# Performance work log

Measured on AMD Instinct MI355X. Metric: run time of the kernel, lower is better.

Reference implementation:

```python
"""Hybrid diffusion / flow-matching backbone block over latent tokens (2 trunk layers).

Inputs:
  x     (BATCH, SEQ, D_MODEL)      noisy latent tokens on a grid of width GRID_W (row = t // GRID_W, col = t % GRID_W)
  c     (BATCH, D_MODEL)           per-sample conditioning vector (timestep + pooled condition)
  ctx   (BATCH, CTX_LEN, D_MODEL)  context tokens, processed as an un-noised prefix by the same layer weights
  c_ctx (D_MODEL,)                 learned constant conditioning vector used for the context tokens
  plus all layer parameters.
Output:
  (BATCH, SEQ, D_MODEL) latent stream after the final RMSNorm.

Layer pattern: even layers = [GQA (qk-RMSNorm, 2-D axial rotary) || 2-D neighbourhood attention]
as parallel head groups of one combined input projection and one output projection; odd layers =
Fourier (2-D DFT, real part) token mixing over 4 channel groups + linear map. Every layer ends with a
gated ConvFFN (depthwise width-3 conv between up-projection and SiLU gate). adaLN shift/scale/gate
modulate every sub-layer; RMSNorm pre-norm; plain residual adds.
"""
import jax, jax.numpy as jnp
from jax import lax

D_MODEL = 1024
BATCH = 4
SEQ = 4096
DEPTH = 2

GRID_W = 64
CTX_LEN = 256
HEAD_DIM_A = 128
HEADS_A = D_MODEL // (2 * HEAD_DIM_A)
KV_HEADS_A = HEADS_A // 2
GROUP_A = HEADS_A // KV_HEADS_A
HEAD_DIM_B = 64
HEADS_B = D_MODEL // (2 * HEAD_DIM_B)
NA_MAX_ROWS = 8
NA_WIN_COLS = 16
Q_BLOCK = 128
FOURIER_GROUPS = 4
D_FF = 2816
CONV_W = 3
ROPE_THETA = 10000.0
ROPE_PAIRS_AXIS = HEAD_DIM_A // 4
EPS = 1e-6
QA_COLS = HEADS_A * HEAD_DIM_A
KA_COLS = KV_HEADS_A * HEAD_DIM_A
B_COLS = HEADS_B * HEAD_DIM_B
Q_COLS = QA_COLS + B_COLS
IN_COLS = Q_COLS + 2 * KA_COLS + 2 * B_COLS
MIX_WIDTH = QA_COLS + B_COLS


def rmsnorm(x, g):
    xf = x.astype(jnp.float32)
    y = xf * lax.rsqrt(jnp.mean(xf * xf, axis=-1, keepdims=True) + EPS)
    return (y * g.astype(jnp.float32)).astype(x.dtype)


def adaln(vec, w, b):
    m = jax.nn.silu(vec) @ w + b
    return jnp.split(m[..., None, :], 6, axis=-1)


def modulate(h, shift, scale):
    return h * (1.0 + scale) + shift


def heads(t, n):
    return t.reshape(*t.shape[:-1], n, -1)


def axial_rope(length):
    t = jnp.arange(length)
    row = (t // GRID_W).astype(jnp.float32)
    col = (t % GRID_W).astype(jnp.float32)
    freqs = ROPE_THETA ** (-jnp.arange(ROPE_PAIRS_AXIS, dtype=jnp.float32) / ROPE_PAIRS_AXIS)
    ang = jnp.concatenate([row[:, None] * freqs, col[:, None] * freqs], axis=-1)
    return jnp.cos(ang)[:, None, :], jnp.sin(ang)[:, None, :]


def apply_rope(x, cos, sin):
    xf = x.astype(jnp.float32).reshape(*x.shape[:-1], -1, 2)
    x0, x1 = xf[..., 0], xf[..., 1]
    out = jnp.stack([x0 * cos - x1 * sin, x0 * sin + x1 * cos], axis=-1)
    return out.reshape(x.shape).astype(x.dtype)


def attend(q, k, v):
    s = jnp.einsum('bqkgd,bskd->bkgqs', q, k).astype(jnp.float32)
    p = jax.nn.softmax(s, axis=-1).astype(v.dtype)
    o = jnp.einsum('bkgqs,bskd->bqkgd', p, v)
    return o.reshape(*o.shape[:2], -1)


def gqa_blocks(q, k, v):
    bn, length = q.shape[:2]
    nb = length // Q_BLOCK
    qb = q.reshape(bn, nb, Q_BLOCK, KV_HEADS_A, GROUP_A, HEAD_DIM_A).transpose(1, 0, 2, 3, 4, 5)
    o = lax.map(lambda qi: attend(qi, k, v), qb)
    return o.transpose(1, 0, 2, 3).reshape(bn, length, -1)


def neighbourhood_attention(q, k, v, ck, cv, rpb):
    bn, length, nh, hd = q.shape
    rows = length // GRID_W
    wr = min(NA_MAX_ROWS, rows)
    grid = lambda t: t.reshape(bn, rows, GRID_W, nh, hd)
    kg, vg = grid(k), grid(v)
    r = jnp.arange(rows)
    col = jnp.arange(GRID_W)
    row_start = jnp.clip(r - wr // 2, 0, rows - wr)
    col_idx = (jnp.clip(col - NA_WIN_COLS // 2, 0, GRID_W - NA_WIN_COLS)[:, None]
               + jnp.arange(NA_WIN_COLS))
    row_off = row_start[:, None] + jnp.arange(wr) - r[:, None] + NA_MAX_ROWS - 1
    col_off = col_idx - col[:, None] + NA_WIN_COLS - 1
    n_win = wr * NA_WIN_COLS

    def row_block(args):
        q_r, r0, off_r = args
        kw = lax.dynamic_slice_in_dim(kg, r0, wr, axis=1)[:, :, col_idx]
        vw = lax.dynamic_slice_in_dim(vg, r0, wr, axis=1)[:, :, col_idx]
        bias = rpb[:, off_r][:, :, col_off].transpose(0, 2, 1, 3)
        s_win = jnp.einsum('bchd,bicjhd->bhcij', q_r, kw).astype(jnp.float32) + bias.astype(jnp.float32)
        s_ctx = jnp.einsum('bchd,bshd->bhcs', q_r, ck).astype(jnp.float32)
        s = jnp.concatenate([s_win.reshape(bn, nh, GRID_W, n_win), s_ctx], axis=-1)
        p = jax.nn.softmax(s, axis=-1).astype(v.dtype)
        p_win = p[..., :n_win].reshape(bn, nh, GRID_W, wr, NA_WIN_COLS)
        o = (jnp.einsum('bhcij,bicjhd->bchd', p_win, vw)
             + jnp.einsum('bhcs,bshd->bchd', p[..., n_win:], cv))
        return o.reshape(bn, GRID_W, nh * hd)

    o = lax.map(row_block, (grid(q).transpose(1, 0, 2, 3, 4), row_start, row_off))
    return o.transpose(1, 0, 2, 3).reshape(bn, length, nh * hd)


def attention_mixer(h, hc, w_in, w_out, q_g, k_g, rpb, ctx_out):
    bn, length, _ = h.shape
    kv_splits = [KA_COLS, 2 * KA_COLS, 2 * KA_COLS + B_COLS]
    qa, qb, ka, va, kb, vb = jnp.split(h @ w_in, [QA_COLS, Q_COLS] + [Q_COLS + s for s in kv_splits], axis=-1)
    cka, cva, ckb, cvb = jnp.split(hc @ w_in[:, Q_COLS:], kv_splits, axis=-1)
    scale_a = HEAD_DIM_A ** -0.5
    scale_b = HEAD_DIM_B ** -0.5
    cos, sin = axial_rope(length)
    qa = apply_rope(rmsnorm(heads(qa, HEADS_A), q_g), cos, sin) * scale_a
    ka = apply_rope(rmsnorm(heads(ka, KV_HEADS_A), k_g), cos, sin)
    cka = rmsnorm(heads(cka, KV_HEADS_A), k_g)
    cva = heads(cva, KV_HEADS_A)
    oa = gqa_blocks(qa, jnp.concatenate([ka, cka], axis=1),
                    jnp.concatenate([heads(va, KV_HEADS_A), cva], axis=1))
    ckb = heads(ckb, HEADS_B)
    cvb = heads(cvb, HEADS_B)
    ob = neighbourhood_attention(heads(qb, HEADS_B) * scale_b, heads(kb, HEADS_B), heads(vb, HEADS_B),
                                 ckb, cvb, rpb)
    y = jnp.concatenate([oa, ob], axis=-1) @ w_out
    if not ctx_out:
        return y, None
    cq = hc @ w_in[:, :Q_COLS]
    cqa, cqb = jnp.split(cq, [QA_COLS], axis=-1)
    cqa = (rmsnorm(heads(cqa, HEADS_A), q_g) * scale_a).reshape(*hc.shape[:2], KV_HEADS_A, GROUP_A, HEAD_DIM_A)
    coa = attend(cqa, cka, cva)
    cqb = (heads(cqb, HEADS_B) * scale_b)[:, :, :, None, :]
    cob = attend(cqb.reshape(*hc.shape[:2], HEADS_B, 1, HEAD_DIM_B), ckb, cvb)
    yc = jnp.concatenate([coa, cob], axis=-1) @ w_out
    return y, yc


def fourier_mixer(h, w_out):
    bn, length, d = h.shape
    hg = h.astype(jnp.float32).reshape(bn, length, FOURIER_GROUPS, d // FOURIER_GROUPS)
    y = jnp.fft.fft2(hg, axes=(1, 3), norm='ortho').real
    return y.reshape(bn, length, d).astype(h.dtype) @ w_out


def conv_ffn(h, w_up, conv_w, conv_b, w_down):
    u = h @ w_up
    up = jnp.pad(u, ((0, 0), (1, 1), (0, 0)))
    u = up[:, :-2] * conv_w[0] + up[:, 1:-1] * conv_w[1] + up[:, 2:] * conv_w[2] + conv_b
    g, val = jnp.split(u, 2, axis=-1)
    return (jax.nn.silu(g) * val) @ w_down


def setup_inputs(seed: int = 0) -> dict:
    key = jax.random.key(seed)
    ks = jax.random.split(key, 20)
    n_even = (DEPTH + 1) // 2
    n_odd = DEPTH // 2
    nrm = lambda k, shape, s: jax.random.normal(k, shape, jnp.float32) * s
    return {
        "x": nrm(ks[0], (BATCH, SEQ, D_MODEL), 1.0),
        "c": nrm(ks[1], (BATCH, D_MODEL), 1.0),
        "ctx": nrm(ks[2], (BATCH, CTX_LEN, D_MODEL), 1.0),
        "c_ctx": nrm(ks[3], (D_MODEL,), 1.0),
        "mod_w": nrm(ks[4], (DEPTH, D_MODEL, 6 * D_MODEL), 0.5 * D_MODEL ** -0.5),
        "mod_b": nrm(ks[5], (DEPTH, 6 * D_MODEL), 0.02),
        "norm1_g": 1.0 + nrm(ks[6], (DEPTH, D_MODEL), 0.02),
        "norm2_g": 1.0 + nrm(ks[7], (DEPTH, D_MODEL), 0.02),
        "attn_w_in": nrm(ks[8], (n_even, D_MODEL, IN_COLS), D_MODEL ** -0.5),
        "attn_w_out": nrm(ks[9], (n_even, MIX_WIDTH, D_MODEL), MIX_WIDTH ** -0.5),
        "q_norm_g": 1.0 + nrm(ks[10], (n_even, HEAD_DIM_A), 0.02),
        "k_norm_g": 1.0 + nrm(ks[11], (n_even, HEAD_DIM_A), 0.02),
        "na_rpb": nrm(ks[12], (n_even, HEADS_B, 2 * NA_MAX_ROWS - 1, 2 * NA_WIN_COLS - 1), 0.1),
        "fourier_w_out": nrm(ks[13], (n_odd, D_MODEL, D_MODEL), D_MODEL ** -0.5),
        "ffn_w_up": nrm(ks[14], (DEPTH, D_MODEL, 2 * D_FF), D_MODEL ** -0.5),
        "ffn_conv_w": nrm(ks[15], (DEPTH, CONV_W, 2 * D_FF), CONV_W ** -0.5),
        "ffn_conv_b": nrm(ks[16], (DEPTH, 2 * D_FF), 0.02),
        "ffn_w_down": nrm(ks[17], (DEPTH, D_FF, D_MODEL), D_FF ** -0.5),
        "final_g": 1.0 + nrm(ks[18], (D_MODEL,), 0.02),
    }


def reference(x, c, ctx, c_ctx, mod_w, mod_b, norm1_g, norm2_g, attn_w_in, attn_w_out, q_norm_g,
              k_norm_g, na_rpb, fourier_w_out, ffn_w_up, ffn_conv_w, ffn_conv_b, ffn_w_down, final_g):
    for i in range(DEPTH):
        ctx_live = any(j % 2 == 0 for j in range(i + 1, DEPTH))
        sh1, sc1, g1, sh2, sc2, g2 = adaln(c, mod_w[i], mod_b[i])
        h = modulate(rmsnorm(x, norm1_g[i]), sh1, sc1)
        need_hc = (i % 2 == 0) or ctx_live
        if need_hc:
            csh1, csc1, cg1, csh2, csc2, cg2 = adaln(c_ctx, mod_w[i], mod_b[i])
            hc = modulate(rmsnorm(ctx, norm1_g[i]), csh1, csc1)
        if i % 2 == 0:
            e = i // 2
            y, yc = attention_mixer(h, hc, attn_w_in[e], attn_w_out[e], q_norm_g[e], k_norm_g[e],
                                    na_rpb[e], ctx_live)
        else:
            y = fourier_mixer(h, fourier_w_out[i // 2])
            yc = fourier_mixer(hc, fourier_w_out[i // 2]) if ctx_live else None
        x = x + g1 * y
        x = x + g2 * conv_ffn(modulate(rmsnorm(x, norm2_g[i]), sh2, sc2),
                              ffn_w_up[i], ffn_conv_w[i], ffn_conv_b[i], ffn_w_down[i])
        if ctx_live:
            ctx = ctx + cg1 * yc
            ctx = ctx + cg2 * conv_ffn(modulate(rmsnorm(ctx, norm2_g[i]), csh2, csc2),
                                       ffn_w_up[i], ffn_conv_w[i], ffn_conv_b[i], ffn_w_down[i])
    return rmsnorm(x, final_g)
```

## Files before the change

### kernel.hip

```cpp
#include <hip/hip_runtime.h>
#include <hip/hip_cooperative_groups.h>
#include <cstdio>
#include <cstdint>
namespace cg = cooperative_groups;

#define LAS __attribute__((address_space(3)))
typedef unsigned short bf16_t;
typedef short bf16x8 __attribute__((ext_vector_type(8)));
typedef short s16x4 __attribute__((ext_vector_type(4)));
typedef short v4i16_t __attribute__((ext_vector_type(4)));
typedef float f32x4 __attribute__((ext_vector_type(4)));
typedef float f32x8 __attribute__((ext_vector_type(8)));
typedef float f32x16 __attribute__((ext_vector_type(16)));
typedef unsigned u32x4 __attribute__((ext_vector_type(4)));
typedef unsigned u32x2 __attribute__((ext_vector_type(2)));

#ifndef SECMASK
#define SECMASK 0xFFFF
#endif
#define SEC(k) ((SECMASK >> (k)) & 1)
#ifndef MK_SPLIT
#define MK_SPLIT 0
#endif

// ... 454 lines not shown
        if (nloc == 0u) { xcd_barrier_complete(bar, b.x, nloc, nx); b.st[0] = nloc; b.st[1] = nx; }
        const unsigned old = xb_add(&bar[XB_XSUB(b.x)], 1u);
        const unsigned gen = old / nloc;
        if (old + 1u == (gen + 1u) * nloc) {
            __builtin_amdgcn_fence(__ATOMIC_RELEASE, "agent");
            asm volatile("s_waitcnt vmcnt(0)" ::: "memory");
            const unsigned og = xb_add(&bar[XB_TOP], 1u);
            const unsigned tg = og / nx;
            if (og + 1u == (tg + 1u) * nx) xb_add(&bar[XB_TOPGEN], 1u);
            else XB_SPIN(xb_ld(&bar[XB_TOPGEN]) == tg, bar);
            __builtin_amdgcn_fence(__ATOMIC_ACQUIRE, "agent");
            xb_add(&bar[XB_XGEN(b.x)], 1u);
            asm volatile("s_waitcnt vmcnt(0)" ::: "memory");
        } else {
            XB_SPIN(xb_ld(&bar[XB_XGEN(b.x)]) == gen, bar);
            __builtin_amdgcn_fence(__ATOMIC_ACQUIRE, "agent");
            asm volatile("s_waitcnt vmcnt(0)" ::: "memory");
        }
    }
    __syncthreads();
}

struct Args { const float* in[19]; float* out; unsigned char* ws; int ph_lo, ph_hi; };
enum { I_X = 0, I_C, I_CTX, I_CCTX, I_MODW, I_MODB, I_N1G, I_N2G, I_WIN, I_WOUT, I_QG, I_KG, I_RPB, I_FW, I_WUP, I_CW, I_CB, I_WDN, I_FG };

__device__ __forceinline__ s16x4 vtr(const LAS unsigned char* p) { return __builtin_bit_cast(s16x4, __builtin_amdgcn_ds_read_tr16_b64_v4i16((LAS v4i16_t*)p)); }

__device__ __forceinline__ int up_perm(int n) { return n < FF ? ((n >> 7) * 256 + (n & 127)) : ((((n - FF) >> 7) * 256) + 128 + ((n - FF) & 127)); }

__device__ __forceinline__ void transpose_tile(const float* __restrict__ W, int N, bf16_t* __restrict__ WT, int ldt, int tk, int tn, bool perm, LAS float* scr) {
    const int tid = threadIdx.x;
#pragma unroll
    for (int i = 0; i < 8; ++i) { const int kk = (tid >> 6) + 8 * i, nn = tid & 63; scr[kk * 65 + nn] = W[(size_t)(tk * 64 + kk) * N + tn * 64 + nn]; }
    __syncthreads();
    { const int nn = tid >> 3, kc = tid & 7; float v[8];
#pragma unroll
      for (int e = 0; e < 8; ++e) v[e] = scr[(kc * 8 + e) * 65 + nn];
      const int n = tn * 64 + nn, nrow = perm ? up_perm(n) : n;
      u32x4 w; w.x = pk2(v[0], v[1]); w.y = pk2(v[2], v[3]); w.z = pk2(v[4], v[5]); w.w = pk2(v[6], v[7]);
      *(u32x4*)(WT + (size_t)nrow * ldt + tk * 64 + kc * 8) = w; }
    __syncthreads();
}

__device__ __forceinline__ void adaln_item(const Args& a, int item, float* MOD, LAS float* sv, LAS float* red) {
    const int tid = threadIdx.x, l = item / 96, j = item % 96;
    const float* c = a.in[I_C]; const float* cc = a.in[I_CCTX];
    for (int idx = tid; idx < 5 * 1024; idx += 512) { const int r = idx >> 10, k = idx & 1023; const float v = r < 4 ? c[r * 1024 + k] : cc[k]; sv[idx] = v / (1.f + __expf(-v)); }
    __syncthreads();
    const int col = tid & 63, kg = tid >> 6;
    const float* w = a.in[I_MODW] + (size_t)l * 1024 * 6144 + j * 64 + col;
    float acc[5] = {0.f, 0.f, 0.f, 0.f, 0.f};
    for (int k = kg * 128; k < kg * 128 + 128; ++k) { const float wv = w[(size_t)k * 6144];
#pragma unroll
        for (int r = 0; r < 5; ++r) acc[r] += sv[r * 1024 + k] * wv; }
#pragma unroll
    for (int r = 0; r < 5; ++r) red[(kg * 5 + r) * 64 + col] = acc[r];
    __syncthreads();
    if (tid < 320) { const int r = tid >> 6, cl = tid & 63; float s = 0.f;
#pragma unroll
        for (int g = 0; g < 8; ++g) s += red[(g * 5 + r) * 64 + cl];
        MOD[(size_t)(l * 5 + r) * 6144 + j * 64 + cl] = s + a.in[I_MODB][l * 6144 + j * 64 + cl]; }
    __syncthreads();
}

__device__ __forceinline__ void p0_prologue(const Args& a, LAS unsigned char* lds, int G, int bx) {
    unsigned char* ws = a.ws;
    const int tid = threadIdx.x;
    {
        const long gt = (long)bx * 512 + tid, GT = (long)G * 512;
        bf16_t* dftc = (bf16_t*)(ws + WS_DFTC);
        for (long i = gt; i < 512 * 256; i += GT) { const int row = (int)(i >> 8), n = (int)(i & 255), ri = row >> 8, m = row & 255; float s, c; sincospif((float)((m * n) & 255) * (1.f / 128.f), &s, &c); dftc[i] = (bf16_t)f2bf(ri ? -s : c); }
        bf16_t* f1 = (bf16_t*)(ws + WS_F1);
        for (long i = gt; i < 128 * 128; i += GT) { const int row = (int)(i >> 7), col = (int)(i & 127), ro = row >> 6, k1 = row & 63, ri = col >> 6, t1 = col & 63; float s, c; sincospif((float)((k1 * t1) & 63) * (1.f / 32.f), &s, &c);
            const float v = (ro == 0) ? (ri == 0 ? c : s) : (ri == 0 ? -s : c); f1[i] = (bf16_t)f2bf(v); }
        bf16_t* f2 = (bf16_t*)(ws + WS_F2);
        for (long i = gt; i < 64 * 128; i += GT) { const int k2 = (int)(i >> 7), col = (int)(i & 127), ri = col >> 6, t2 = col & 63; float s, c; sincospif((float)((k2 * t2) & 63) * (1.f / 32.f), &s, &c); f2[i] = (bf16_t)f2bf(ri == 0 ? c : s); }
        float2* tw = (float2*)(ws + WS_TW);
        for (long i = gt; i < 4096; i += GT) { float s, c; sincospif((float)i * (1.f / 2048.f), &s, &c); tw[i] = make_float2(c, s); }
        float2* rope = (float2*)(ws + WS_ROPE);
        for (long i = gt; i < 64 * 32; i += GT) { const int pos = (int)(i >> 5), j = (int)(i & 31); const float fr = powf(10000.f, -(float)j / 32.f); const float ang = (float)pos * fr; rope[i] = make_float2(cosf(ang), sinf(ang)); }
    }
    LAS float* scr = (LAS float*)lds;
    for (int it = bx; it < 192; it += G) adaln_item(a, it, (float*)(ws + WS_MOD), scr, scr + 5 * 1024);
    for (int t = bx; t < 5376; t += G) {
        if (t < 640) transpose_tile(a.in[I_WIN], NIN, (bf16_t*)(ws + WS_WIN), DM, t / 40, t % 40, false, scr);
        else if (t < 896) { const int u = t - 640; transpose_tile(a.in[I_WOUT], DM, (bf16_t*)(ws + WS_WO), DM, u / 16, u % 16, false, scr); }
        else if (t < 1152) { const int u = t - 896; transpose_tile(a.in[I_FW], DM, (bf16_t*)(ws + WS_WF), DM, u / 16, u % 16, false, scr); }
        else if (t < 3968) { const int u = t - 1152, l = u / 1408, v = u % 1408; transpose_tile(a.in[I_WUP] + (size_t)l * DM * NUP, NUP, (bf16_t*)(ws + WS_WUP) + (size_t)l * NUP * DM, DM, v / 88, v % 88, true, scr); }
        else { const int u = t - 3968, l = u / 704, v = u % 704; transpose_tile(a.in[I_WDN] + (size_t)l * FF * DM, DM, (bf16_t*)(ws + WS_WDN) + (size_t)l * DM * FF, FF, v / 16, v % 16, false, scr); }
    }
}

__device__ __forceinline__ void norm_mod_phase(const float* __restrict__ xl, const float* __restrict__ xc, bool with_ctx, const float* __restrict__ gain,
                                               const float* __restrict__ MODl, int chunk, bf16_t* __restrict__ out, int G, int bx) {
    const int wid = threadIdx.x >> 6, lane = threadIdx.x & 63;
    const int nrows = with_ctx ? MQ : ML;
    for (int row = bx * 8 + wid; row < nrows; row += G * 8) {
        int b, t; if (with_ctx) { b = row / LT; t = row - b * LT; } else { b = row >> 12; t = row & 4095; }
        const float* src = (t < LSEQ) ? xl + ((size_t)b * LSEQ + t) * DM : xc + ((size_t)b * CTXL + (t - LSEQ)) * DM;
        const float* mrow = MODl + (size_t)((t < LSEQ) ? b : 4) * 6144 + chunk * 1024;
        f32x4 v[4]; float ss = 0.f;
#pragma unroll
        for (int j = 0; j < 4; ++j) { v[j] = *(const f32x4*)(src + j * 256 + lane * 4); ss += v[j][0] * v[j][0] + v[j][1] * v[j][1] + v[j][2] * v[j][2] + v[j][3] * v[j][3]; }
        ss = wave_sum(ss);
        const float rstd = rsqrtf(ss * (1.f / 1024.f) + EPS);
#pragma unroll
        for (int j = 0; j < 4; ++j) { const int c = j * 256 + lane * 4;
            const f32x4 g = *(const f32x4*)(gain + c), sh = *(const f32x4*)(mrow + c), sc = *(const f32x4*)(mrow + 1024 + c);
            const f32x4 y = (v[j] * rstd * g) * (sc + 1.f) + sh;
            u32x2 w; w.x = pk2(y[0], y[1]); w.y = pk2(y[2], y[3]);
            *(u32x2*)(out + (size_t)row * DM + c) = w; }
    }
}

__device__ __forceinline__ void final_norm_phase(float* __restrict__ x, const float* __restrict__ gain, int G, int bx) {
    const int wid = threadIdx.x >> 6, lane = threadIdx.x & 63;
    for (int row = bx * 8 + wid; row < ML; row += G * 8) {
        float* src = x + (size_t)row * DM;
        f32x4 v[4]; float ss = 0.f;
#pragma unroll
        for (int j = 0; j < 4; ++j) { v[j] = *(const f32x4*)(src + j * 256 + lane * 4); ss += v[j][0] * v[j][0] + v[j][1] * v[j][1] + v[j][2] * v[j][2] + v[j][3] * v[j][3]; }
        ss = wave_sum(ss);
        const float rstd = rsqrtf(ss * (1.f / 1024.f) + EPS);
#pragma unroll
        for (int j = 0; j < 4; ++j) { const int c = j * 256 + lane * 4; const f32x4 g = *(const f32x4*)(gain + c); *(f32x4*)(src + c) = v[j] * rstd * g; }
    }
}

__device__ __forceinline__ void qknorm_phase(bf16_t* __restrict__ QKV, const float* __restrict__ qg, const float* __restrict__ kg, const float2* __restrict__ rope, int G, int bx) {
    const int wid = threadIdx.x >> 6, lane = threadIdx.x & 63;
    const long total = (long)MQ * 6;
    for (long wi = (long)bx * 8 + wid; wi < total; wi += (long)G * 8) {
        const int row = (int)(wi / 6), slot = (int)(wi - (long)row * 6);
        const int b = row / LT, t = row - b * LT;
        const bool isctx = t >= LSEQ;
        if (isctx && slot < 4) continue;
        const int col0 = slot < 4 ? slot * 128 : 1024 + (slot - 4) * 128;
        const float* gw = slot < 4 ? qg : kg;
        unsigned* p = (unsigned*)(QKV + (size_t)row * NIN + col0) + lane;
        const unsigned raw = *p;
        float x0 = bf2f(raw & 0xffffu), x1 = bf2f(raw >> 16);
        const float ss = wave_sum(x0 * x0 + x1 * x1);
        const float rstd = rsqrtf(ss * (1.f / 128.f) + EPS);
        x0 = x0 * rstd * gw[2 * lane]; x1 = x1 * rstd * gw[2 * lane + 1];
        if (!isctx) {
            const int pos = lane < 32 ? (t >> 6) : (t & 63);
            const float2 cs = rope[pos * 32 + (lane & 31)];
            const float y0 = x0 * cs.x - x1 * cs.y, y1 = x0 * cs.y + x1 * cs.x; x0 = y0; x1 = y1;
        }
        *p = pk2(x0, x1);
    }
}

constexpr int NA_VPITCH = 144, NA_VBUF = 32 * NA_VPITCH;
constexpr int NA_MOFF = 8 * NA_VBUF;
__device__ __forceinline__ void na_item(const bf16_t* __restrict__ QKV, const float* __restrict__ rpb, bf16_t* __restrict__ MIX, int b, int hb, int r, LAS unsigned char* lds) {
    const int tid = threadIdx.x, wid = __builtin_amdgcn_readfirstlane(tid >> 6), lane = tid & 63, n = lane & 15, kq = lane >> 4;
    const int qg = wid & 3, kh = wid >> 2;
    const int c0 = qg * 16, kc0 = (qg == 0) ? 0 : (qg == 1) ? 8 : (qg == 2) ? 24 : 32;
    const int r0 = min(max(r - 4, 0), 56);
    const bf16_t* base = QKV + (size_t)b * LT * NIN;
    const bf16_t* qp = base + (size_t)(r * 64 + c0 + n) * NIN + 512 + hb * 64 + 8 * kq;
    const bf16x8 qf0 = *(const bf16x8*)qp, qf1 = *(const bf16x8*)(qp + 32);
    f32x4 s[16];
#pragma unroll
    for (int kb = 0; kb < 16; ++kb) {
        const int tok = kh == 0 ? ((r0 + (kb >> 1)) * 64 + kc0 + 16 * (kb & 1) + n) : (LSEQ + 16 * kb + n);
        const bf16_t* kp = base + (size_t)tok * NIN + 1536 + hb * 64 + 8 * kq;
        const bf16x8 a0 = *(const bf16x8*)kp, a1 = *(const bf16x8*)(kp + 32);
        f32x4 acc = {0.f, 0.f, 0.f, 0.f};
        acc = __builtin_amdgcn_mfma_f32_16x16x32_bf16(a0, qf0, acc, 0, 0, 0);
        acc = __builtin_amdgcn_mfma_f32_16x16x32_bf16(a1, qf1, acc, 0, 0, 0);
        s[kb] = acc;
    }
    float mx = -1e30f;
    if (kh == 0) {
        const int c = c0 + n, cs = min(max(c - 8, 0), 48);
        const float* rp = rpb + hb * 15 * 31;
#pragma unroll
        for (int kb = 0; kb < 16; ++kb) { const int i = kb >> 1, ro = r0 + i - r + 7;
#pragma unroll
            for (int j = 0; j < 4; ++j) { const int kc = kc0 + 16 * (kb & 1) + 4 * kq + j; const bool valid = (kc >= cs) && (kc < cs + 16);
                const int co = min(max(kc - c + 15, 0), 30);
                const float bias = rp[ro * 31 + co];
                const float v = valid ? s[kb][j] * 0.125f + bias : -1e30f; s[kb][j] = v; mx = fmaxf(mx, v); } }
    } else {
#pragma unroll
        for (int kb = 0; kb < 16; ++kb)
#pragma unroll
            for (int j = 0; j < 4; ++j) { const float v = s[kb][j] * 0.125f; s[kb][j] = v; mx = fmaxf(mx, v); }
    }
    mx = fmaxf(mx, __shfl_xor(mx, 16)); mx = fmaxf(mx, __shfl_xor(mx, 32));
    float lsum = 0.f;
#pragma unroll
    for (int kb = 0; kb < 16; ++kb)
#pragma unroll
        for (int j = 0; j < 4; ++j) { const float p = __builtin_amdgcn_exp2f((s[kb][j] - mx) * 1.4426950408889634f); s[kb][j] = p; lsum += p; }
    lsum += __shfl_xor(lsum, 16); lsum += __shfl_xor(lsum, 32);
    f32x4 o[4];
#pragma unroll
    for (int d = 0; d < 4; ++d) o[d] = (f32x4){0.f, 0.f, 0.f, 0.f};
    LAS unsigned char* vbuf = lds + wid * NA_VBUF;
    const int vrow = lane >> 1, vhalf = lane & 1;
    const LAS unsigned char* trp = vbuf + (4 * kq + (n >> 2)) * NA_VPITCH + (n & 3) * 8;
#pragma unroll
    for (int t = 0; t < 8; ++t) {
        const int tok0 = kh == 0 ? ((r0 + t) * 64 + kc0) : (LSEQ + 32 * t);
        const bf16_t* vp = base + (size_t)(tok0 + vrow) * NIN + 2048 + hb * 64 + vhalf * 32;
        const u32x4 v0 = *(const u32x4*)vp, v1 = *(const u32x4*)(vp + 8), v2 = *(const u32x4*)(vp + 16), v3 = *(const u32x4*)(vp + 24);
        LAS u32x4* wp = (LAS u32x4*)(vbuf + vrow * NA_VPITCH + vhalf * 64);
        wp[0] = v0; wp[1] = v1; wp[2] = v2; wp[3] = v3;
        u32x4 bw; bw.x = cvt_pk_bf16(s[2 * t][0], s[2 * t][1]); bw.y = cvt_pk_bf16(s[2 * t][2], s[2 * t][3]); bw.z = cvt_pk_bf16(s[2 * t + 1][0], s[2 * t + 1][1]); bw.w = cvt_pk_bf16(s[2 * t + 1][2], s[2 * t + 1][3]);
        const bf16x8 bfr = __builtin_bit_cast(bf16x8, bw);
#pragma unroll
        for (int d = 0; d < 4; ++d) {
            const s16x4 lo = vtr(trp + d * 32), hi = vtr(trp + 16 * NA_VPITCH + d * 32);
            const bf16x8 afr = (bf16x8){lo[0], lo[1], lo[2], lo[3], hi[0], hi[1], hi[2], hi[3]};
            o[d] = __builtin_amdgcn_mfma_f32_16x16x32_bf16(afr, bfr, o[d], 0, 0, 0);
        }
    }
    LAS float* mb = (LAS float*)(lds + NA_MOFF) + (qg * 64 + lane) * 18;
    if (kh == 1) { mb[0] = mx; mb[1] = lsum;
#pragma unroll
        for (int d = 0; d < 4; ++d)
#pragma unroll
            for (int j = 0; j < 4; ++j) mb[2 + d * 4 + j] = o[d][j]; }
    __syncthreads();
    if (kh == 0) {
        const float m1 = mb[0], l1 = mb[1];
        const float m = fmaxf(mx, m1), e0 = __builtin_amdgcn_exp2f((mx - m) * 1.4426950408889634f), e1 = __builtin_amdgcn_exp2f((m1 - m) * 1.4426950408889634f);
        const float inv = 1.f / (lsum * e0 + l1 * e1);
        bf16_t* op = MIX + (size_t)(b * LSEQ + r * 64 + c0 + n) * DM + 512 + hb * 64 + 4 * kq;
#pragma unroll
        for (int d = 0; d < 4; ++d) { float y[4];
#pragma unroll
            for (int j = 0; j < 4; ++j) y[j] = (o[d][j] * e0 + mb[2 + d * 4 + j] * e1) * inv;
            u32x2 w; w.x = pk2(y[0], y[1]); w.y = pk2(y[2], y[3]);
            *(u32x2*)(op + d * 16) = w; }
    }
    __syncthreads();
}

__device__ __forceinline__ void attention_phase(const bf16_t* __restrict__ QKV, const float* __restrict__ rpb, bf16_t* __restrict__ MIX, unsigned char* lds_g, LAS unsigned char* lds, int G, int vcu) {
    if (SEC(4)) for (int it = vcu; it < 256; it += G) {
        const int combo = it >> 5, w = it & 31, b = combo >> 1, kvh = combo & 1, g = w >> 4, qb = w & 15, h = kvh * 2 + g;
        const bf16_t* base = QKV + (size_t)b * LT * NIN;
        att::attn_dense_body(base + (size_t)(qb * 256) * NIN + h * 128, base + 1024 + kvh * 128, base + 1280 + kvh * 128,
                             MIX + (size_t)(b * LSEQ + qb * 256) * DM + h * 128, LT, (char*)lds_g);
    }
    const int per = (2048 + G - 1) / G;
    if (SEC(5)) for (int it = vcu * per; it < min(2048, (vcu + 1) * per); ++it) {
        const int combo = it >> 6, r = it & 63, b = combo >> 3, hb = combo & 7;
        na_item(QKV, rpb, MIX, b, hb, r, lds);
    }
}

__device__ __forceinline__ void convgate_phase(const bf16_t* __restrict__ U, bf16_t* __restrict__ ACT, const float* __restrict__ cw, const float* __restrict__ cb, int chunk, int G, int bx) {
    constexpr int RCH = 8, NCV = FF / 8;
    const long total = (long)(CHROWS / RCH) * NCV;
    for (long idx = (long)bx * 512 + threadIdx.x; idx < total; idx += (long)G * 512) {
        const int cv = (int)(idx % NCV), rc = (int)(idx / NCV);
        const int c = cv * 8, np = (c >> 7) * 256 + (c & 127);
        const int t0 = rc * RCH;
        float wg[3][8], wv[3][8], bg[8], bv[8];
#pragma unroll
        for (int j = 0; j < 3; ++j)
#pragma unroll
            for (int e = 0; e < 8; ++e) { wg[j][e] = cw[j * NUP + c + e]; wv[j][e] = cw[j * NUP + FF + c + e]; }
#pragma unroll
        for (int e = 0; e < 8; ++e) { bg[e] = cb[c + e]; bv[e] = cb[FF + c + e]; }
        float pg[8], pv[8], cg_[8], cv_[8], ng[8], nv[8];
        auto ld = [&](int t, float* g8, float* v8) {
            if (t < 0 || t >= CHROWS || ((t >> 12) != (t0 >> 12))) {
#pragma unroll
                for (int e = 0; e < 8; ++e) { g8[e] = 0.f; v8[e] = 0.f; }
            } else {
                const u32x4 a = *(const u32x4*)(U + (size_t)t * NUP + np), bq = *(const u32x4*)(U + (size_t)t * NUP + np + 128);
#pragma unroll
                for (int e = 0; e < 4; ++e) { g8[2 * e] = bf2f(a[e] & 0xffffu); g8[2 * e + 1] = bf2f(a[e] >> 16); v8[2 * e] = bf2f(bq[e] & 0xffffu); v8[2 * e + 1] = bf2f(bq[e] >> 16); }
            }
        };
        ld(t0 - 1, pg, pv); ld(t0, cg_, cv_);
#pragma unroll
        for (int i = 0; i < RCH; ++i) {
            ld(t0 + i + 1, ng, nv);
            float y[8];
#pragma unroll
            for (int e = 0; e < 8; ++e) {
                const float gg = pg[e] * wg[0][e] + cg_[e] * wg[1][e] + ng[e] * wg[2][e] + bg[e];
                const float vv = pv[e] * wv[0][e] + cv_[e] * wv[1][e] + nv[e] * wv[2][e] + bv[e];
                y[e] = gg / (1.f + __expf(-gg)) * vv;
            }
            u32x4 w; w.x = pk2(y[0], y[1]); w.y = pk2(y[2], y[3]); w.z = pk2(y[4], y[5]); w.w = pk2(y[6], y[7]);
            *(u32x4*)(ACT + ((size_t)chunk * CHROWS + t0 + i) * FF + c) = w;
#pragma unroll
            for (int e = 0; e < 8; ++e) { pg[e] = cg_[e]; pv[e] = cv_[e]; cg_[e] = ng[e]; cv_[e] = nv[e]; }
        }
    }
}

template <int STAGE>
__device__ __forceinline__ void fft_phase(const bf16_t* __restrict__ IN, bf16_t* __restrict__ OUT, const bf16_t* __restrict__ F, const float2* __restrict__ TW, LAS unsigned char* lds, int G, int bx) {
    constexpr int MB = STAGE == 1 ? 8 : 4, PITCH = 528;
    const int tid = threadIdx.x, wid = __builtin_amdgcn_readfirstlane(tid >> 6), lane = tid & 63, n = lane & 15, kq = lane >> 4;
    for (int it = bx; it < 1024; it += G) {
        const int g = it & 3, t = (it >> 2) & 63, b = it >> 8;
#pragma unroll
        for (int i = 0; i < 8; ++i) { const int cid = tid + 512 * i, row = cid >> 5, cc = cid & 31, ri = row >> 6, tt = row & 63;
            const size_t srow = STAGE == 1 ? ((size_t)b * 4096 + tt * 64 + t) : (((size_t)b * 64 + t) * 64 + tt);
            const u32x4 v = *(const u32x4*)(IN + srow * 2048 + g * 512 + ri * 256 + cc * 8);
            *(LAS u32x4*)(lds + row * PITCH + cc * 16) = v; }
        __syncthreads();
        f32x4 acc[MB][2];
#pragma unroll
        for (int mb = 0; mb < MB; ++mb) { acc[mb][0] = (f32x4){0.f, 0.f, 0.f, 0.f}; acc[mb][1] = (f32x4){0.f, 0.f, 0.f, 0.f}; }
#pragma unroll 1
        for (int ks = 0; ks < 4; ++ks) {
            bf16x8 bfr[2];
#pragma unroll
            for (int j = 0; j < 2; ++j) { const int nb = 2 * wid + j;
                const LAS unsigned char* p = lds + (ks * 32 + 8 * kq + (n >> 2)) * PITCH + (nb * 16 + 4 * (n & 3)) * 2;
                const s16x4 lo = vtr(p), hi = vtr(p + 4 * PITCH);
                bfr[j] = (bf16x8){lo[0], lo[1], lo[2], lo[3], hi[0], hi[1], hi[2], hi[3]}; }
#pragma unroll
            for (int mb = 0; mb < MB; ++mb) { const bf16x8 afr = *(const bf16x8*)(F + (mb * 16 + n) * 128 + ks * 32 + 8 * kq);
                acc[mb][0] = __builtin_amdgcn_mfma_f32_16x16x32_bf16(afr, bfr[0], acc[mb][0], 0, 0, 0);
                acc[mb][1] = __builtin_amdgcn_mfma_f32_16x16x32_bf16(afr, bfr[1], acc[mb][1], 0, 0, 0); }
        }
        if constexpr (STAGE == 1) {
#pragma unroll
            for (int mb = 0; mb < 4; ++mb)
#pragma unroll
                for (int jj = 0; jj < 4; ++jj) { const int k1 = mb * 16 + 4 * kq + jj; const float2 cs = TW[k1 * t];
                    bf16_t* orow = OUT + (((size_t)b * 64 + k1) * 64 + t) * 2048 + g * 512;
#pragma unroll
                    for (int j = 0; j < 2; ++j) { const float re = acc[mb][j][jj], im = acc[mb + 4][j][jj]; const int col = (2 * wid + j) * 16 + n;
                        orow[col] = (bf16_t)f2bf(re * cs.x + im * cs.y); orow[256 + col] = (bf16_t)f2bf(im * cs.x - re * cs.y); } }
        } else {
#pragma unroll
            for (int mb = 0; mb < 4; ++mb)
#pragma unroll
                for (int jj = 0; jj < 4; ++jj) { const int k2 = mb * 16 + 4 * kq + jj;
                    bf16_t* orow = OUT + ((size_t)b * 4096 + t + 64 * k2) * 1024 + g * 256;
#pragma unroll
                    for (int j = 0; j < 2; ++j) orow[(2 * wid + j) * 16 + n] = (bf16_t)f2bf(acc[mb][j][jj] * (1.f / 1024.f)); }
        }
        __syncthreads();
    }
}

#define FFN_LAYER(l) \
    if (SEC(1) && RUN) norm_mod_phase(a.out, nullptr, false, a.in[I_N2G] + (l) * DM, MOD + (size_t)(l) * 5 * 6144, 3, H, G, bx); \
    SEAM(); \
    if (RUN) { pg8::Gemm g{H, (const bf16_t*)(ws + WS_WUP) + (size_t)(l) * NUP * DM, DM, DM, DM, 30, 254, -1}; pg8::StaticOrder S; S.init_tiles(65, NUP / 256, G, bx); \
        pg8::EpiConvGate E{ACT, a.in[I_CW] + (size_t)(l) * 3 * NUP, a.in[I_CB] + (size_t)(l) * NUP}; if (SEC(2)) pg8::gemm_phase(lds, g, S, E); } \
    SEAM(); \
    if (RUN) { pg8::Gemm g{ACT, (const bf16_t*)(ws + WS_WDN) + (size_t)(l) * DM * FF, FF, FF, FF, 30, 256, 0}; pg8::StaticOrder S; S.init(ML, DM, G, bx); pg8::EpiResid E{a.out, a.out, MOD + (size_t)(l) * 5 * 6144 + 5 * 1024}; if (SEC(6)) pg8::gemm_phase(lds, g, S, E); } \
    SEAM();
constexpr int NPH = 10 + 4 * NCH + 10;
__global__ void __launch_bounds__(512, 2) fwd_kernel(Args a) {
    extern __shared__ __attribute__((aligned(16))) unsigned char lds_g[];
    LAS unsigned char* lds = (LAS unsigned char*)lds_g;
    const int G = gridDim.x, bx = blockIdx.x;
    const int vcu = (G % 8 == 0) ? (bx % 8) * (G / 8) + bx / 8 : bx;
    unsigned char* ws = a.ws;
    bf16_t* H = (bf16_t*)(ws + WS_H); bf16_t* QKV = (bf16_t*)(ws + WS_QKV); bf16_t* MIX = (bf16_t*)(ws + WS_MIX);
    bf16_t* ACT = (bf16_t*)(ws + WS_ACT);
    bf16_t* Z = (bf16_t*)(ws + WS_Z); bf16_t* A1 = (bf16_t*)(ws + WS_A1); bf16_t* Y = (bf16_t*)(ws + WS_Y);
    float* MOD = (float*)(ws + WS_MOD);
    const int lo = a.ph_lo, hi = a.ph_hi;
    int ph = 0;
    volatile LAS unsigned* xst = (volatile LAS unsigned*)(lds + LDS_BYTES - 16);
    if (threadIdx.x == 0) { xst[0] = 0u; xst[1] = 0u; }
    __syncthreads();
    const XcdBarrier xbar = xcd_barrier_post((unsigned*)(ws + WS_BAR), xst);
    if (hi < 0) cg::this_grid().sync();
#if MK_SPLIT
#define SEAM() do { ++ph; } while (0)
#else
#define SEAM() do { if (lo <= ph && ph + 1 < hi) xcd_barrier(xbar); ++ph; } while (0)
#endif
#define RUN (lo <= ph && ph < hi)


    if (SEC(0) && RUN) p0_prologue(a, lds, G, bx);
    SEAM();
    if (SEC(1) && RUN) norm_mod_phase(a.in[I_X], a.in[I_CTX], true, a.in[I_N1G], MOD, 0, H, G, bx);
    SEAM();
    if (RUN) { pg8::Gemm g{H, (const bf16_t*)(ws + WS_WIN), DM, DM, DM, 30, 256, 0}; pg8::StaticOrder S; S.init(MQ, NIN, G, bx); pg8::EpiStore E{QKV, NIN}; if (SEC(2)) pg8::gemm_phase(lds, g, S, E); }
    SEAM();
    if (SEC(3) && RUN) qknorm_phase(QKV, a.in[I_QG], a.in[I_KG], (const float2*)(ws + WS_ROPE), G, bx);
    SEAM();
    if ((SEC(4) || SEC(5)) && RUN) attention_phase(QKV, a.in[I_RPB], MIX, lds_g, lds, G, vcu);
    SEAM();
    if (RUN) { pg8::Gemm g{MIX, (const bf16_t*)(ws + WS_WO), DM, DM, DM, 30, 256, 0}; pg8::StaticOrder S; S.init(ML, DM, G, bx); pg8::EpiResid E{a.in[I_X], a.out, MOD + 2048}; if (SEC(6)) pg8::gemm_phase(lds, g, S, E); }
    SEAM();
    FFN_LAYER(0);
    if (SEC(1) && RUN) norm_mod_phase(a.out, nullptr, false, a.in[I_N1G] + DM, MOD + 5 * 6144, 0, H, G, bx);
    SEAM();
    if (RUN) { pg8::Gemm g{H, (const bf16_t*)(ws + WS_DFTC), DM, 256, 256, 1, 256, 0}; pg8::StaticOrder S; S.init(ML, 2048, G, bx); pg8::EpiStore E{Z, 2048}; if (SEC(2)) pg8::gemm_phase(lds, g, S, E); }
    SEAM();
    if (SEC(7) && RUN) fft_phase<1>(Z, A1, (const bf16_t*)(ws + WS_F1), (const float2*)(ws + WS_TW), lds, G, bx);
    SEAM();
    if (SEC(7) && RUN) fft_phase<2>(A1, Y, (const bf16_t*)(ws + WS_F2), (const float2*)(ws + WS_TW), lds, G, bx);
    SEAM();
    if (RUN) { pg8::Gemm g{Y, (const bf16_t*)(ws + WS_WF), DM, DM, DM, 30, 256, 0}; pg8::StaticOrder S; S.init(ML, DM, G, bx); pg8::EpiResid E{a.out, a.out, MOD + 5 * 6144 + 2048}; if (SEC(6)) pg8::gemm_phase(lds, g, S, E); }
    SEAM();
// ... 34 lines not shown
```

Before: 1.476 ms.

## Reuse neighbourhood-attention V rows across consecutive query rows in LDS ring buffer

The neighbourhood-attention work per block is restructured from one query row per call into a loop over a contiguous run of rows for the same batch and head. An 8-slot ring buffer of V rows, plus the context V tokens and the relative position bias table, is kept in LDS. Only the one new V row is fetched per step, and that fetch is issued early so it overlaps the QK and softmax work. This removes repeated global V loads and per-wave LDS staging. The cost is a larger LDS footprint and an up-front load whenever a new segment starts.

```diff
diff --git a/kernel.hip b/kernel.hip
--- a/kernel.hip
+++ b/kernel.hip
@@ -630,93 +630,110 @@
     }
 }
 
-constexpr int NA_VPITCH = 144, NA_VBUF = 32 * NA_VPITCH;
-constexpr int NA_MOFF = 8 * NA_VBUF;
-__device__ __forceinline__ void na_item(const bf16_t* __restrict__ QKV, const float* __restrict__ rpb, bf16_t* __restrict__ MIX, int b, int hb, int r, LAS unsigned char* lds) {
+constexpr int NA_PITCH = 144, NA_SLOT = 64 * NA_PITCH;
+constexpr int NA_CTXV = 8 * NA_SLOT;
+constexpr int NA_MB = NA_CTXV + 256 * NA_PITCH;
+constexpr int NA_RPB = NA_MB + 4 * 64 * 18 * 4;
+static_assert(NA_RPB + 15 * 31 * 4 <= LDS_BYTES - 16, "NA LDS map");
+__device__ __forceinline__ void na_block(const bf16_t* __restrict__ QKV, const float* __restrict__ rpb, bf16_t* __restrict__ MIX, int b, int hb, int r_begin, int r_end, LAS unsigned char* lds) {
     const int tid = threadIdx.x, wid = __builtin_amdgcn_readfirstlane(tid >> 6), lane = tid & 63, n = lane & 15, kq = lane >> 4;
     const int qg = wid & 3, kh = wid >> 2;
     const int c0 = qg * 16, kc0 = (qg == 0) ? 0 : (qg == 1) ? 8 : (qg == 2) ? 24 : 32;
-    const int r0 = min(max(r - 4, 0), 56);
     const bf16_t* base = QKV + (size_t)b * LT * NIN;
-    const bf16_t* qp = base + (size_t)(r * 64 + c0 + n) * NIN + 512 + hb * 64 + 8 * kq;
-    const bf16x8 qf0 = *(const bf16x8*)qp, qf1 = *(const bf16x8*)(qp + 32);
-    f32x4 s[16];
-#pragma unroll
-    for (int kb = 0; kb < 16; ++kb) {
-        const int tok = kh == 0 ? ((r0 + (kb >> 1)) * 64 + kc0 + 16 * (kb & 1) + n) : (LSEQ + 16 * kb + n);
-        const bf16_t* kp = base + (size_t)tok * NIN + 1536 + hb * 64 + 8 * kq;
-        const bf16x8 a0 = *(const bf16x8*)kp, a1 = *(const bf16x8*)(kp + 32);
-        f32x4 acc = {0.f, 0.f, 0.f, 0.f};
-        acc = __builtin_amdgcn_mfma_f32_16x16x32_bf16(a0, qf0, acc, 0, 0, 0);
-        acc = __builtin_amdgcn_mfma_f32_16x16x32_bf16(a1, qf1, acc, 0, 0, 0);
-        s[kb] = acc;
-    }
-    float mx = -1e30f;
-    if (kh == 0) {
-        const int c = c0 + n, cs = min(max(c - 8, 0), 48);
-        const float* rp = rpb + hb * 15 * 31;
-#pragma unroll
-        for (int kb = 0; kb < 16; ++kb) { const int i = kb >> 1, ro = r0 + i - r + 7;
-#pragma unroll
-            for (int j = 0; j < 4; ++j) { const int kc = kc0 + 16 * (kb & 1) + 4 * kq + j; const bool valid = (kc >= cs) && (kc < cs + 16);
-                const int co = min(max(kc - c + 15, 0), 30);
-                const float bias = rp[ro * 31 + co];
-                const float v = valid ? s[kb][j] * 0.125f + bias : -1e30f; s[kb][j] = v; mx = fmaxf(mx, v); } }
-    } else {
+    const bf16_t* vbase = base + 2048 + hb * 64;
+    LAS float* rp = (LAS float*)(lds + NA_RPB);
+    int r0p = min(max(r_begin - 4, 0), 56);
+    {
+        for (int i = tid; i < 15 * 31; i += 512) rp[i] = rpb[hb * 15 * 31 + i];
+#pragma unroll
+        for (int i = 0; i < 4; ++i) { const int cid = tid + 512 * i, tok = cid >> 3, cc = cid & 7;
+            *(LAS u32x4*)(lds + NA_CTXV + tok * NA_PITCH + cc * 16) = *(const u32x4*)(vbase + (size_t)(LSEQ + tok) * NIN + cc * 8); }
+#pragma unroll
+        for (int i = 0; i < 8; ++i) { const int cid = tid + 512 * i, row = cid >> 9, tok = (cid >> 3) & 63, cc = cid & 7, gr = r0p + row;
+            *(LAS u32x4*)(lds + (gr & 7) * NA_SLOT + tok * NA_PITCH + cc * 16) = *(const u32x4*)(vbase + (size_t)(gr * 64 + tok) * NIN + cc * 8); }
+    }
+    __syncthreads();
+    for (int r = r_begin; r < r_end; ++r) {
+        const int r0 = min(max(r - 4, 0), 56);
+        const bool newrow = (r0 != r0p);
+        u32x4 nvv = {0u, 0u, 0u, 0u};
+        if (newrow) nvv = *(const u32x4*)(vbase + (size_t)((r0 + 7) * 64 + (tid >> 3)) * NIN + (tid & 7) * 8);
+        const bf16_t* qp = base + (size_t)(r * 64 + c0 + n) * NIN + 512 + hb * 64 + 8 * kq;
+        const bf16x8 qf0 = *(const bf16x8*)qp, qf1 = *(const bf16x8*)(qp + 32);
+        f32x4 s[16];
+#pragma unroll
+        for (int kb = 0; kb < 16; ++kb) {
+            const int tok = kh == 0 ? ((r0 + (kb >> 1)) * 64 + kc0 + 16 * (kb & 1) + n) : (LSEQ + 16 * kb + n);
+            const bf16_t* kp = base + (size_t)tok * NIN + 1536 + hb * 64 + 8 * kq;
+            const bf16x8 a0 = *(const bf16x8*)kp, a1 = *(const bf16x8*)(kp + 32);
+            f32x4 acc = {0.f, 0.f, 0.f, 0.f};
+            acc = __builtin_amdgcn_mfma_f32_16x16x32_bf16(a0, qf0, acc, 0, 0, 0);
+            acc = __builtin_amdgcn_mfma_f32_16x16x32_bf16(a1, qf1, acc, 0, 0, 0);
+            s[kb] = acc;
+        }
+        float mx = -1e30f;
+        if (kh == 0) {
+            const int c = c0 + n, cs = min(max(c - 8, 0), 48);
+#pragma unroll
+            for (int kb = 0; kb < 16; ++kb) { const int i = kb >> 1, ro = r0 + i - r + 7;
+#pragma unroll
+                for (int j = 0; j < 4; ++j) { const int kc = kc0 + 16 * (kb & 1) + 4 * kq + j; const bool valid = (kc >= cs) && (kc < cs + 16);
+                    const int co = min(max(kc - c + 15, 0), 30);
+                    const float bias = rp[ro * 31 + co];
+                    const float v = valid ? s[kb][j] * 0.125f + bias : -1e30f; s[kb][j] = v; mx = fmaxf(mx, v); } }
+        } else {
+#pragma unroll
+            for (int kb = 0; kb < 16; ++kb)
+#pragma unroll
+                for (int j = 0; j < 4; ++j) { const float v = s[kb][j] * 0.125f; s[kb][j] = v; mx = fmaxf(mx, v); }
+        }
+        mx = fmaxf(mx, __shfl_xor(mx, 16)); mx = fmaxf(mx, __shfl_xor(mx, 32));
+        float lsum = 0.f;
 #pragma unroll
         for (int kb = 0; kb < 16; ++kb)
 #pragma unroll
-            for (int j = 0; j < 4; ++j) { const float v = s[kb][j] * 0.125f; s[kb][j] = v; mx = fmaxf(mx, v); }
-    }
-    mx = fmaxf(mx, __shfl_xor(mx, 16)); mx = fmaxf(mx, __shfl_xor(mx, 32));
-    float lsum = 0.f;
-#pragma unroll
-    for (int kb = 0; kb < 16; ++kb)
-#pragma unroll
-        for (int j = 0; j < 4; ++j) { const float p = __builtin_amdgcn_exp2f((s[kb][j] - mx) * 1.4426950408889634f); s[kb][j] = p; lsum += p; }
-    lsum += __shfl_xor(lsum, 16); lsum += __shfl_xor(lsum, 32);
-    f32x4 o[4];
-#pragma unroll
-    for (int d = 0; d < 4; ++d) o[d] = (f32x4){0.f, 0.f, 0.f, 0.f};
-    LAS unsigned char* vbuf = lds + wid * NA_VBUF;
-    const int vrow = lane >> 1, vhalf = lane & 1;
-    const LAS unsigned char* trp = vbuf + (4 * kq + (n >> 2)) * NA_VPITCH + (n & 3) * 8;
-#pragma unroll
-    for (int t = 0; t < 8; ++t) {
-        const int tok0 = kh == 0 ? ((r0 + t) * 64 + kc0) : (LSEQ + 32 * t);
-        const bf16_t* vp = base + (size_t)(tok0 + vrow) * NIN + 2048 + hb * 64 + vhalf * 32;
-        const u32x4 v0 = *(const u32x4*)vp, v1 = *(const u32x4*)(vp + 8), v2 = *(const u32x4*)(vp + 16), v3 = *(const u32x4*)(vp + 24);
-        LAS u32x4* wp = (LAS u32x4*)(vbuf + vrow * NA_VPITCH + vhalf * 64);
-        wp[0] = v0; wp[1] = v1; wp[2] = v2; wp[3] = v3;
-        u32x4 bw; bw.x = cvt_pk_bf16(s[2 * t][0], s[2 * t][1]); bw.y = cvt_pk_bf16(s[2 * t][2], s[2 * t][3]); bw.z = cvt_pk_bf16(s[2 * t + 1][0], s[2 * t + 1][1]); bw.w = cvt_pk_bf16(s[2 * t + 1][2], s[2 * t + 1][3]);
-        const bf16x8 bfr = __builtin_bit_cast(bf16x8, bw);
-#pragma unroll
-        for (int d = 0; d < 4; ++d) {
-            const s16x4 lo = vtr(trp + d * 32), hi = vtr(trp + 16 * NA_VPITCH + d * 32);
-            const bf16x8 afr = (bf16x8){lo[0], lo[1], lo[2], lo[3], hi[0], hi[1], hi[2], hi[3]};
-            o[d] = __builtin_amdgcn_mfma_f32_16x16x32_bf16(afr, bfr, o[d], 0, 0, 0);
-        }
-    }
-    LAS float* mb = (LAS float*)(lds + NA_MOFF) + (qg * 64 + lane) * 18;
-    if (kh == 1) { mb[0] = mx; mb[1] = lsum;
-#pragma unroll
-        for (int d = 0; d < 4; ++d)
-#pragma unroll
-            for (int j = 0; j < 4; ++j) mb[2 + d * 4 + j] = o[d][j]; }
-    __syncthreads();
-    if (kh == 0) {
-        const float m1 = mb[0], l1 = mb[1];
-        const float m = fmaxf(mx, m1), e0 = __builtin_amdgcn_exp2f((mx - m) * 1.4426950408889634f), e1 = __builtin_amdgcn_exp2f((m1 - m) * 1.4426950408889634f);
-        const float inv = 1.f / (lsum * e0 + l1 * e1);
-        bf16_t* op = MIX + (size_t)(b * LSEQ + r * 64 + c0 + n) * DM + 512 + hb * 64 + 4 * kq;
-#pragma unroll
-        for (int d = 0; d < 4; ++d) { float y[4];
-#pragma unroll
-            for (int j = 0; j < 4; ++j) y[j] = (o[d][j] * e0 + mb[2 + d * 4 + j] * e1) * inv;
-            u32x2 w; w.x = pk2(y[0], y[1]); w.y = pk2(y[2], y[3]);
-            *(u32x2*)(op + d * 16) = w; }
-    }
-    __syncthreads();
+            for (int j = 0; j < 4; ++j) { const float p = __builtin_amdgcn_exp2f((s[kb][j] - mx) * 1.4426950408889634f); s[kb][j] = p; lsum += p; }
+        lsum += __shfl_xor(lsum, 16); lsum += __shfl_xor(lsum, 32);
+        if (newrow) *(LAS u32x4*)(lds + ((r0 + 7) & 7) * NA_SLOT + (tid >> 3) * NA_PITCH + (tid & 7) * 16) = nvv;
+        __syncthreads();
+        f32x4 o[4];
+#pragma unroll
+        for (int d = 0; d < 4; ++d) o[d] = (f32x4){0.f, 0.f, 0.f, 0.f};
+        const int lane_off = (4 * kq + (n >> 2)) * NA_PITCH + (n & 3) * 8;
+#pragma unroll
+        for (int t = 0; t < 8; ++t) {
+            const LAS unsigned char* trp = lds + (kh == 0 ? (((r0 + t) & 7) * NA_SLOT + kc0 * NA_PITCH) : (NA_CTXV + 32 * t * NA_PITCH)) + lane_off;
+            u32x4 bw; bw.x = cvt_pk_bf16(s[2 * t][0], s[2 * t][1]); bw.y = cvt_pk_bf16(s[2 * t][2], s[2 * t][3]); bw.z = cvt_pk_bf16(s[2 * t + 1][0], s[2 * t + 1][1]); bw.w = cvt_pk_bf16(s[2 * t + 1][2], s[2 * t + 1][3]);
+            const bf16x8 bfr = __builtin_bit_cast(bf16x8, bw);
+#pragma unroll
+            for (int d = 0; d < 4; ++d) {
+                const s16x4 lo = vtr(trp + d * 32), hi = vtr(trp + 16 * NA_PITCH + d * 32);
+                const bf16x8 afr = (bf16x8){lo[0], lo[1], lo[2], lo[3], hi[0], hi[1], hi[2], hi[3]};
+                o[d] = __builtin_amdgcn_mfma_f32_16x16x32_bf16(afr, bfr, o[d], 0, 0, 0);
+            }
+        }
+        LAS float* mb = (LAS float*)(lds + NA_MB) + (qg * 64 + lane) * 18;
+        if (kh == 1) { mb[0] = mx; mb[1] = lsum;
+#pragma unroll
+            for (int d = 0; d < 4; ++d)
+#pragma unroll
+                for (int j = 0; j < 4; ++j) mb[2 + d * 4 + j] = o[d][j]; }
+        __syncthreads();
+        if (kh == 0) {
+            const float m1 = mb[0], l1 = mb[1];
+            const float m = fmaxf(mx, m1), e0 = __builtin_amdgcn_exp2f((mx - m) * 1.4426950408889634f), e1 = __builtin_amdgcn_exp2f((m1 - m) * 1.4426950408889634f);
+            const float inv = 1.f / (lsum * e0 + l1 * e1);
+            bf16_t* op = MIX + (size_t)(b * LSEQ + r * 64 + c0 + n) * DM + 512 + hb * 64 + 4 * kq;
+#pragma unroll
+            for (int d = 0; d < 4; ++d) { float y[4];
+#pragma unroll
+                for (int j = 0; j < 4; ++j) y[j] = (o[d][j] * e0 + mb[2 + d * 4 + j] * e1) * inv;
+                u32x2 w; w.x = pk2(y[0], y[1]); w.y = pk2(y[2], y[3]);
+                *(u32x2*)(op + d * 16) = w; }
+        }
+        __syncthreads();
+        r0p = r0;
+    }
 }
 
 __device__ __forceinline__ void attention_phase(const bf16_t* __restrict__ QKV, const float* __restrict__ rpb, bf16_t* __restrict__ MIX, unsigned char* lds_g, LAS unsigned char* lds, int G, int vcu) {
@@ -727,10 +744,9 @@
                              MIX + (size_t)(b * LSEQ + qb * 256) * DM + h * 128, LT, (char*)lds_g);
     }
     const int per = (2048 + G - 1) / G;
-    if (SEC(5)) for (int it = vcu * per; it < min(2048, (vcu + 1) * per); ++it) {
-        const int combo = it >> 6, r = it & 63, b = combo >> 3, hb = combo & 7;
-        na_item(QKV, rpb, MIX, b, hb, r, lds);
-    }
+    if (SEC(5)) { int it = vcu * per; const int end = min(2048, (vcu + 1) * per);
+        while (it < end) { const int combo = it >> 6, seg_end = min(end, (combo + 1) * 64), r_begin = it & 63;
+            na_block(QKV, rpb, MIX, combo >> 3, combo & 7, r_begin, r_begin + (seg_end - it), lds); it = seg_end; } }
 }
 
 __device__ __forceinline__ void convgate_phase(const bf16_t* __restrict__ U, bf16_t* __restrict__ ACT, const float* __restrict__ cw, const float* __restrict__ cb, int chunk, int G, int bx) {
```

After: 1.427 ms. 1.03x faster.
